# Optimization experiments

Hardware: AMD Instinct MI355X
Metric: run time of the kernel (lower is better)

## Reference

```python
"""One inference step (DEPTH layers) of a hybrid streaming encoder with parallel head groups.

Each layer: pre-RMSNorm -> one combined input projection whose columns are split into
  * head group A: forgetting attention (FoX): 8 heads x 64, QK-norm, per-head forget gate,
    logit[t,s] += sum_{s<j<=t} log f[j], causal per frame, output gated by SiLU(gate_a)
  * head group B: S5 diagonal complex SSM: 32 channel groups of 16, each driving a 64-dim
    complex state (ZOH, associative scan), y = Re(C x) + D u, GELU + half-GLU, gated by SiLU(gate_s)
-> concatenation of both groups -> one output projection -> residual add.
16 learned meta tokens are prepended to the new streams (group i) and dropped from y_prompt.

Inputs:
  x_prompt (BATCH, SEQ, D_MODEL), x_sample (DEC_BATCH, DEC_SEQ, D_MODEL)
  cache_k, cache_v   (DEPTH, DEC_BATCH, PAST_LEN, N_HEADS, HEAD_DIM)  QK-normed keys / values
  cache_logf         (DEPTH, DEC_BATCH, PAST_LEN, N_HEADS)            log forget value per row
  state_s5_re/_im    (DEPTH, DEC_BATCH, N_SSM_GROUPS, SSM_STATE)      S5 complex state
  + weights.
Output tuple:
  y_prompt          (BATCH, SEQ, D_MODEL)
  y_sample          (DEC_BATCH, DEC_SEQ, D_MODEL)
  new_k_prompt      (DEPTH, BATCH, N_META+SEQ, N_HEADS, HEAD_DIM)
  new_v_prompt      (DEPTH, BATCH, N_META+SEQ, N_HEADS, HEAD_DIM)
  new_logf_prompt   (DEPTH, BATCH, N_META+SEQ, N_HEADS)
  new_s5_re_prompt  (DEPTH, BATCH, N_SSM_GROUPS, SSM_STATE)
  new_s5_im_prompt  (DEPTH, BATCH, N_SSM_GROUPS, SSM_STATE)
  new_k_sample      (DEPTH, DEC_BATCH, DEC_SEQ, N_HEADS, HEAD_DIM)
  new_v_sample      (DEPTH, DEC_BATCH, DEC_SEQ, N_HEADS, HEAD_DIM)
  new_logf_sample   (DEPTH, DEC_BATCH, DEC_SEQ, N_HEADS)
  new_s5_re_sample  (DEPTH, DEC_BATCH, N_SSM_GROUPS, SSM_STATE)
  new_s5_im_sample  (DEPTH, DEC_BATCH, N_SSM_GROUPS, SSM_STATE)
"""
import math
import jax, jax.numpy as jnp
from jax import lax

D_MODEL = 1024
BATCH = 2
SEQ = 16384
DEPTH = 1
DEC_BATCH = 32
DEC_SEQ = 16
PAST_LEN = 1024

N_META = 16
N_HEADS = 8
HEAD_DIM = 64
D_ATT = N_HEADS * HEAD_DIM
SSM_GROUP = 16
D_SSM = 512
N_SSM_GROUPS = D_SSM // SSM_GROUP
SSM_STATE = 64
D_MIX = D_ATT + D_SSM
Q_BLOCK = 128
EPS = 1e-6
NEG_INF = -1e30
D_IN = 3 * D_ATT + N_HEADS + D_ATT + 2 * D_SSM
SPLITS = (D_ATT, 2 * D_ATT, 3 * D_ATT, 3 * D_ATT + N_HEADS, 4 * D_ATT + N_HEADS,
          4 * D_ATT + N_HEADS + D_SSM)


def rms_norm(x, g):
    xf = x.astype(jnp.float32)
    y = xf * lax.rsqrt(jnp.mean(xf * xf, axis=-1, keepdims=True) + EPS)
    return (y * g.astype(jnp.float32)).astype(x.dtype)


def mixer_inputs(x, norm_g, w_in, b_f, q_norm_g, k_norm_g):
    bsz, L = x.shape[0], x.shape[1]
    z = rms_norm(x, norm_g) @ w_in
    q, k, v, f_logit, gate_a, u, gate_s = jnp.split(z, SPLITS, axis=-1)
    q = rms_norm(q.reshape(bsz, L, N_HEADS, HEAD_DIM), q_norm_g)
    k = rms_norm(k.reshape(bsz, L, N_HEADS, HEAD_DIM), k_norm_g)
    v = v.reshape(bsz, L, N_HEADS, HEAD_DIM)
    logf = jax.nn.log_sigmoid(f_logit.astype(jnp.float32) + b_f.astype(jnp.float32))
    u = u.reshape(bsz, L, N_SSM_GROUPS, SSM_GROUP)
    return q, k, v, logf, gate_a, u, gate_s


def fox_attend(q, k, v, cum_q, cum_k, q_pos):
    s = jnp.einsum('bthd,bshd->bhts', q, k, preferred_element_type=jnp.float32) * (HEAD_DIM ** -0.5)
    bias = jnp.swapaxes(cum_q, 1, 2)[:, :, :, None] - jnp.swapaxes(cum_k, 1, 2)[:, :, None, :]
    mask = jnp.arange(k.shape[1])[None, :] <= q_pos[:, None]
    p = jax.nn.softmax(jnp.where(mask, s + bias, NEG_INF), axis=-1)
    return jnp.einsum('bhts,bshd->bthd', p.astype(v.dtype), v)


def fox_prompt(q, k, v, logf):
    bsz, L = q.shape[0], q.shape[1]
    n_blk = -(-L // Q_BLOCK)
    pad = n_blk * Q_BLOCK - L
    cum = jnp.cumsum(logf, axis=1)
    q_p = jnp.pad(q, ((0, 0), (0, pad), (0, 0), (0, 0)))
    cum_p = jnp.pad(cum, ((0, 0), (0, pad), (0, 0)))

    def one_block(i):
        start = i * Q_BLOCK
        qb = lax.dynamic_slice_in_dim(q_p, start, Q_BLOCK, axis=1)
        cb = lax.dynamic_slice_in_dim(cum_p, start, Q_BLOCK, axis=1)
        return fox_attend(qb, k, v, cb, cum, start + jnp.arange(Q_BLOCK))

    out = lax.map(one_block, jnp.arange(n_blk))
    out = jnp.moveaxis(out, 0, 1).reshape(bsz, n_blk * Q_BLOCK, N_HEADS, HEAD_DIM)
    return out[:, :L]


def fox_sample(q, k, v, logf, cache_k, cache_v, cache_logf):
    past = cache_k.shape[1]
    T = q.shape[1]
    k_all = jnp.concatenate([cache_k.astype(k.dtype), k], axis=1)
    v_all = jnp.concatenate([cache_v.astype(v.dtype), v], axis=1)
    cum = jnp.cumsum(jnp.concatenate([cache_logf.astype(jnp.float32), logf], axis=1), axis=1)
    return fox_attend(q, k_all, v_all, cum[:, past:], cum, past + jnp.arange(T))


def s5_scan(u, x0, a_re, a_im, log_dt, b_re, b_im, c_re, c_im, d):
    f32 = jnp.float32
    A = lax.complex(a_re.astype(f32), a_im.astype(f32))
    dt = jnp.exp(log_dt.astype(f32))[:, None]
    a_bar = jnp.exp(A * dt)
    b_bar = ((a_bar - 1.0) / A)[..., None] * lax.complex(b_re.astype(f32), b_im.astype(f32))
    c = lax.complex(c_re.astype(f32), c_im.astype(f32))
    uf = u.astype(f32)
    bu = jnp.einsum('gph,blgh->blgp', b_bar, uf)
    a_seq = jnp.broadcast_to(a_bar, bu.shape)

    def combine(left, right):
        a1, b1 = left
        a2, b2 = right
        return a2 * a1, a2 * b1 + b2

    a_cum, xs = lax.associative_scan(combine, (a_seq, bu), axis=1)
    xs = xs + a_cum * x0[:, None]
    y = jnp.einsum('ghp,blgp->blgh', c, xs).real + d.astype(f32) * uf
    return y, xs[:, -1]


def mixer_output(att, gate_a, ys, gate_s, w_glu, b_glu, w_out):
    bsz, L = att.shape[0], att.shape[1]
    att = att.reshape(bsz, L, D_ATT) * jax.nn.silu(gate_a)
    z = jax.nn.gelu(ys.reshape(bsz, L, D_SSM)).astype(gate_s.dtype)
    s5 = z * jax.nn.sigmoid(z @ w_glu + b_glu) * jax.nn.silu(gate_s)
    return jnp.concatenate([att, s5], axis=-1) @ w_out


def setup_inputs(seed: int = 0) -> dict:
    key = jax.random.key(seed)
    ks = jax.random.split(key, 24)
    f32 = jnp.float32

    def nrm(k, shape, s):
        return s * jax.random.normal(k, shape, f32)

    G, P = N_SSM_GROUPS, SSM_STATE
    return {
        'x_prompt': nrm(ks[0], (BATCH, SEQ, D_MODEL), 1.0),
        'x_sample': nrm(ks[1], (DEC_BATCH, DEC_SEQ, D_MODEL), 1.0),
        'cache_k': nrm(ks[2], (DEPTH, DEC_BATCH, PAST_LEN, N_HEADS, HEAD_DIM), 1.0),
        'cache_v': nrm(ks[3], (DEPTH, DEC_BATCH, PAST_LEN, N_HEADS, HEAD_DIM), 1.0),
        'cache_logf': jax.nn.log_sigmoid(2.5 + jax.random.normal(ks[4], (DEPTH, DEC_BATCH, PAST_LEN, N_HEADS), f32)),
        'state_s5_re': nrm(ks[5], (DEPTH, DEC_BATCH, G, P), 0.1),
        'state_s5_im': nrm(ks[6], (DEPTH, DEC_BATCH, G, P), 0.1),
        'meta_tokens': nrm(ks[7], (N_META, D_MODEL), 1.0),
        'norm_g': 1.0 + nrm(ks[8], (DEPTH, D_MODEL), 0.02),
        'w_in': nrm(ks[9], (DEPTH, D_MODEL, D_IN), D_MODEL ** -0.5),
        'b_f': jax.random.uniform(ks[10], (DEPTH, N_HEADS), f32, 1.0, 4.0),
        'q_norm_g': 1.0 + nrm(ks[11], (DEPTH, HEAD_DIM), 0.02),
        'k_norm_g': 1.0 + nrm(ks[12], (DEPTH, HEAD_DIM), 0.02),
        's5_a_re': -0.5 + nrm(ks[13], (DEPTH, G, P), 0.01),
        's5_a_im': math.pi * jnp.arange(P, dtype=f32) + nrm(ks[14], (DEPTH, G, P), 0.01),
        's5_log_dt': jax.random.uniform(ks[15], (DEPTH, G), f32, math.log(1e-3), math.log(1e-1)),
        's5_b_re': nrm(ks[16], (DEPTH, G, P, SSM_GROUP), (2 * SSM_GROUP) ** -0.5),
        's5_b_im': nrm(ks[17], (DEPTH, G, P, SSM_GROUP), (2 * SSM_GROUP) ** -0.5),
        's5_c_re': nrm(ks[18], (DEPTH, G, SSM_GROUP, P), (2 * P) ** -0.5),
        's5_c_im': nrm(ks[19], (DEPTH, G, SSM_GROUP, P), (2 * P) ** -0.5),
        's5_d': nrm(ks[20], (DEPTH, G, SSM_GROUP), 1.0),
        'w_glu': nrm(ks[21], (DEPTH, D_SSM, D_SSM), D_SSM ** -0.5),
        'b_glu': nrm(ks[22], (DEPTH, D_SSM), 0.01),
        'w_out': nrm(ks[23], (DEPTH, D_MIX, D_MODEL), D_MIX ** -0.5),
    }


def reference(x_prompt, x_sample, cache_k, cache_v, cache_logf, state_s5_re, state_s5_im,
              meta_tokens, norm_g, w_in, b_f, q_norm_g, k_norm_g, s5_a_re, s5_a_im, s5_log_dt,
              s5_b_re, s5_b_im, s5_c_re, s5_c_im, s5_d, w_glu, b_glu, w_out):
    bp = x_prompt.shape[0]
    meta = jnp.broadcast_to(meta_tokens.astype(x_prompt.dtype)[None], (bp, N_META, D_MODEL))
    hp = jnp.concatenate([meta, x_prompt], axis=1)
    hs = x_sample
    kp, vp, fp, srp, sip = [], [], [], [], []
    kss, vss, fss, srs, sis = [], [], [], [], []
    for l in range(DEPTH):
        proj = (norm_g[l], w_in[l], b_f[l], q_norm_g[l], k_norm_g[l])
        ssm = (s5_a_re[l], s5_a_im[l], s5_log_dt[l], s5_b_re[l], s5_b_im[l],
               s5_c_re[l], s5_c_im[l], s5_d[l])
        outp = (w_glu[l], b_glu[l], w_out[l])

        q, k, v, logf, ga, u, gs = mixer_inputs(hp, *proj)
        att = fox_prompt(q, k, v, logf)
        x0 = jnp.zeros((bp, N_SSM_GROUPS, SSM_STATE), jnp.complex64)
        ys, xl = s5_scan(u, x0, *ssm)
        hp = hp + mixer_output(att, ga, ys, gs, *outp)
        kp.append(k); vp.append(v); fp.append(logf)
        srp.append(xl.real); sip.append(xl.imag)

        q, k, v, logf, ga, u, gs = mixer_inputs(hs, *proj)
        att = fox_sample(q, k, v, logf, cache_k[l], cache_v[l], cache_logf[l])
        x0 = lax.complex(state_s5_re[l].astype(jnp.float32), state_s5_im[l].astype(jnp.float32))
        ys, xl = s5_scan(u, x0, *ssm)
        hs = hs + mixer_output(att, ga, ys, gs, *outp)
        kss.append(k); vss.append(v); fss.append(logf)
        srs.append(xl.real); sis.append(xl.imag)

    y_prompt = hp[:, N_META:]
    y_sample = hs
    new_k_prompt = jnp.stack(kp)
    new_v_prompt = jnp.stack(vp)
    new_logf_prompt = jnp.stack(fp)
    new_s5_re_prompt = jnp.stack(srp)
    new_s5_im_prompt = jnp.stack(sip)
    new_k_sample = jnp.stack(kss)
    new_v_sample = jnp.stack(vss)
    new_logf_sample = jnp.stack(fss)
    new_s5_re_sample = jnp.stack(srs)
    new_s5_im_sample = jnp.stack(sis)
    return (y_prompt, y_sample, new_k_prompt, new_v_prompt, new_logf_prompt,
            new_s5_re_prompt, new_s5_im_prompt, new_k_sample, new_v_sample,
            new_logf_sample, new_s5_re_sample, new_s5_im_sample)
```

## Files before the change

### kernel.hip

```cpp
#include <hip/hip_runtime.h>
#include <stdint.h>
#include <cstdio>

typedef _Float16 h16;
typedef _Float16 h16x8 __attribute__((ext_vector_type(8)));
typedef _Float16 h16x4 __attribute__((ext_vector_type(4)));
typedef float f32x4 __attribute__((ext_vector_type(4)));
#define LAS __attribute__((address_space(3)))

constexpr int DM = 1024, NB = 2, SEQ = 16384, NMETA = 16, LSEQ = SEQ + NMETA, DB = 32, DS = 16, PAST = 1024;
constexpr int NH = 8, HD = 64, DATT = 512, DSSM = 512, NG = 32, SG = 16, NST = 64, DIN = 3080;
constexpr int PADF = 240, LP = 16640;
constexpr int MP = NB * LP;
constexpr int MS = DB * DS;
constexpr int MT = MP + MS;
constexpr int NCH = LP / 64;
constexpr float EPS = 1e-6f;
constexpr int NWAVES = 8, NTHREADS = 512;

constexpr size_t O_YP = 0;
constexpr size_t O_YS = O_YP + (size_t)NB * SEQ * DM;
constexpr size_t O_KP = O_YS + (size_t)DB * DS * DM;
constexpr size_t O_VP = O_KP + (size_t)NB * LSEQ * DATT;
constexpr size_t O_FP = O_VP + (size_t)NB * LSEQ * DATT;
// ... 103 lines not shown
            const unsigned tg = og / nx;
            if (og + 1u == (tg + 1u) * nx) xb_add(&bar[XB_TOPGEN], 1u);
            else XB_SPIN(xb_ld(&bar[XB_TOPGEN]) == tg, bar);
            __builtin_amdgcn_fence(__ATOMIC_ACQUIRE, "agent");
            xb_add(&bar[XB_XGEN(b.x)], 1u);
            asm volatile("s_waitcnt vmcnt(0)" ::: "memory");
        } else {
            XB_SPIN(xb_ld(&bar[XB_XGEN(b.x)]) == gen, bar);
            __builtin_amdgcn_fence(__ATOMIC_ACQUIRE, "agent");
            asm volatile("s_waitcnt vmcnt(0)" ::: "memory");
        }
    }
    __syncthreads();
}

struct Args { const float* in[24]; float* out; unsigned char* ws; };
struct Ctx {
    int tid, lane, wave, vcu, G, gw, NGW;
    const float *xp, *xs, *ck, *cv, *clf, *sre, *sim, *meta, *ng, *win, *bf, *gq, *gk, *are, *aim, *ldt, *bre, *bim, *cre, *cim, *dd, *wglu, *bglu, *wout;
    float* out;
    h16 *WINT, *WGLUT, *WOUTT, *XN, *GA, *U, *GS, *Z, *MIX;
    h16 *Q16, *K16, *V16;
    float *LOGF; double *CUM, *CUMS, *ANCH; float2 *ABAR, *BBAR, *SEND, *XST, *POW; float* WSC; h16 *T1, *T2, *CMF; char *KBT, *NEG1; unsigned* ctl;
};

__device__ __forceinline__ bool row_prompt(int R, int& b, int& t) { if (R >= MP) return false; b = R / LP; t = (R % LP) - PADF; return t >= 0; }

__device__ __forceinline__ void p0_transpose_item(const float* W, int K, int ldw, h16* WT, int k0, int n0, int c0, float* scr, int lane) {
#pragma unroll 8
    for (int i = 0; i < 32; ++i) { const int kk = 2 * i + (lane >> 5); scr[kk * 33 + (lane & 31)] = W[(size_t)(k0 + kk) * ldw + c0 + (lane & 31)]; }
    LDS_WAIT();
    const int c = lane & 7;
#pragma unroll
    for (int j = 0; j < 4; ++j) { const int n = (lane >> 3) + 8 * j; const float* s = scr + (8 * c) * 33 + n;
        h16x8 o = {(h16)s[0 * 33], (h16)s[1 * 33], (h16)s[2 * 33], (h16)s[3 * 33], (h16)s[4 * 33], (h16)s[5 * 33], (h16)s[6 * 33], (h16)s[7 * 33]};
        *(h16x8*)(WT + (size_t)(n0 + n) * K + k0 + 8 * c) = o; }
    LDS_WAIT();
}
__device__ __forceinline__ void p0_tables(const Ctx& C, int idx) {
    const int g = idx >> 6, p = idx & 63;
    const double dt = exp((double)C.ldt[g]), ar = (double)C.are[idx], ai = (double)C.aim[idx];
    const double mag = exp(ar * dt), abr = mag * cos(ai * dt), abi = mag * sin(ai * dt);
    C.ABAR[idx] = make_float2((float)abr, (float)abi);
    { const double m64 = exp(64.0 * ar * dt); C.ABAR[NG * NST + idx] = make_float2((float)(m64 * cos(64.0 * ai * dt)), (float)(m64 * sin(64.0 * ai * dt))); }
    { const double m16 = exp(16.0 * ar * dt); C.ABAR[2 * NG * NST + idx] = make_float2((float)(m16 * cos(16.0 * ai * dt)), (float)(m16 * sin(16.0 * ai * dt))); }
    if (p == 0) C.WSC[g] = (float)exp2(floor(log2(dt)));
    const double den = ar * ar + ai * ai, nr = abr - 1.0, ni = abi;
    const double cr = (nr * ar + ni * ai) / den, ci = (ni * ar - nr * ai) / den;
    for (int h = 0; h < 16; ++h) {
        const double br = (double)C.bre[idx * 16 + h], bi = (double)C.bim[idx * 16 + h];
        C.BBAR[idx * 16 + h] = make_float2((float)(cr * br - ci * bi), (float)(cr * bi + ci * br));
    }
}
__device__ __forceinline__ void p0_row(const Ctx& C, int R, const float* wf) {
    const int lane = C.lane;
    const float* src = nullptr; float* olf = nullptr;
    if (R < MP) { const int b = R / LP, i = R % LP, t = i - PADF;
        if (t >= 0) { src = (t < NMETA) ? C.meta + (size_t)t * DM : C.xp + ((size_t)b * SEQ + (t - NMETA)) * DM; olf = C.out + O_FP + ((size_t)b * LSEQ + t) * NH; } }
    else { const int r = R - MP; src = C.xs + (size_t)r * DM; olf = C.out + O_FS + (size_t)r * NH; }
    uint2* xo = (uint2*)(C.XN + (size_t)R * DM);
    if (!src) {
#pragma unroll
        for (int j = 0; j < 4; ++j) xo[lane + 64 * j] = make_uint2(0u, 0u);
        if (lane < 8) C.LOGF[(size_t)R * 8 + lane] = 0.f;
        return;
    }
    float4 v[4]; float ss = 0.f;
#pragma unroll
    for (int j = 0; j < 4; ++j) { v[j] = ((const float4*)src)[lane + 64 * j]; ss += v[j].x * v[j].x + v[j].y * v[j].y + v[j].z * v[j].z + v[j].w * v[j].w; }
    ss = wave_sum(ss);
    const float rstd = 1.0f / sqrtf(ss * (1.0f / DM) + EPS);
    float fl[8];
#pragma unroll
    for (int h = 0; h < 8; ++h) fl[h] = 0.f;
#pragma unroll
    for (int j = 0; j < 4; ++j) {
        const float4 gv = ((const float4*)C.ng)[lane + 64 * j];
        v[j].x *= rstd * gv.x; v[j].y *= rstd * gv.y; v[j].z *= rstd * gv.z; v[j].w *= rstd * gv.w;
        h16x4 o = {(h16)v[j].x, (h16)v[j].y, (h16)v[j].z, (h16)v[j].w};
        xo[lane + 64 * j] = __builtin_bit_cast(uint2, o);
#pragma unroll
        for (int h = 0; h < 8; ++h) { const float4 w = *(const float4*)&wf[h * 1024 + 4 * (lane + 64 * j)]; fl[h] += v[j].x * w.x + v[j].y * w.y + v[j].z * w.z + v[j].w * w.w; }
    }
    float mine = 0.f;
#pragma unroll
    for (int h = 0; h < 8; ++h) { const float s = wave_sum(fl[h]); if (lane == h) mine = s; }
    if (lane < 8) {
        const float x = mine + C.bf[lane];
        const float lf = fminf(x, 0.f) - log1pf(expf(-fabsf(x)));
        C.LOGF[(size_t)R * 8 + lane] = lf; olf[lane] = lf;
    }
}
__device__ __forceinline__ void phase0(const Ctx& C, unsigned char* lds) {
    float* wf = (float*)lds;
    float* scr = (float*)(lds + 32768 + C.wave * 8448);
    for (int i = C.tid; i < 8192; i += NTHREADS) { const int k = i >> 3, h = i & 7; wf[h * 1024 + k] = C.win[(size_t)k * DIN + 1536 + h]; }
    __syncthreads();
    constexpr int I_IN = 16 * 96, I_GLU = 8 * 16, I_OUT = 16 * 32;
    for (int it = C.gw; it < I_IN + I_GLU + I_OUT; it += C.NGW) {
        int r = it;
        if (r < I_IN) { const int kb = r / 96, nb = r % 96, n0 = 32 * nb;
            const int T = n0 >> 8, bj = (n0 >> 7) & 1, wc = (n0 >> 5) & 3, sec = T >> 1;
            const int c0 = (sec < 3 ? 512 * sec : 512 * sec + 8) + 256 * (T & 1) + 64 * wc + 32 * bj;
            p0_transpose_item(C.win, 1024, DIN, C.WINT, 64 * kb, n0, c0, scr, C.lane); continue; } r -= I_IN;
        if (r < I_GLU) { const int kb = r / 16, nb = r % 16; p0_transpose_item(C.wglu, 512, 512, C.WGLUT, 64 * kb, 32 * nb, 32 * nb, scr, C.lane); continue; } r -= I_GLU;
        { const int kb = r / 32, nb = r % 32; p0_transpose_item(C.wout, 1024, 1024, C.WOUTT, 64 * kb, 32 * nb, 32 * nb, scr, C.lane); }
    }
    for (int it = C.vcu * NTHREADS + C.tid; it < NG * 65 * NST; it += C.G * NTHREADS) {
        const int p = it & 63, n = (it >> 6) % 65, g = it / (65 * 64);
        const double dt = exp((double)C.ldt[g]), e = (double)n * dt, m = exp(e * (double)C.are[g * 64 + p]), th = e * (double)C.aim[g * 64 + p];
        C.POW[it] = make_float2((float)(m * cos(th)), (float)(m * sin(th)));
    }
    { const int gt = C.vcu * NTHREADS + C.tid; if (gt < NG * NST) p0_tables(C, gt); if (gt < 16) *(uint4*)(C.NEG1 + gt * 16) = make_uint4(0xBC00BC00u, 0x0000BC00u, 0u, 0u); }
    for (int R = C.gw; R < MT; R += C.NGW) p0_row(C, R, wf);
}

__device__ __forceinline__ void split3(float x, unsigned& w0, unsigned& w1) {
    const h16 a = (h16)x; const float r1 = x - (float)a; const h16 b = (h16)r1; const float r2 = r1 - (float)b; const h16 c = (h16)r2;
    w0 = (unsigned)__builtin_bit_cast(unsigned short, a) | ((unsigned)__builtin_bit_cast(unsigned short, b) << 16); w1 = (unsigned)__builtin_bit_cast(unsigned short, c);
}
__device__ __forceinline__ void cum_prompt_wg(const Ctx& C, unsigned char* lds, int b, int h) {
    double* part = (double*)lds;
    const size_t base = (size_t)b * LP; const int bh = b * 8 + h;
    for (int vt = C.tid; vt < 520; vt += NTHREADS) { double s = 0.0; for (int i = 0; i < 32; ++i) s += (double)C.LOGF[(base + 32 * vt + i) * 8 + h]; part[vt] = s; }
    __syncthreads();
    if (C.tid == 0) { double r = 0.0; for (int i = 0; i < 520; ++i) { const double t = part[i]; part[i] = r; r += t; } part[520] = r; }
    __syncthreads();
    const unsigned short negbig = __builtin_bit_cast(unsigned short, (h16)-60000.0f);
    for (int vt = C.tid; vt < 520; vt += NTHREADS) {
        double r = part[vt]; const int tau = vt >> 1; const double A = part[2 * tau];
        if ((vt & 1) == 0) C.ANCH[bh * 264 + tau] = A;
        for (int i = 0; i < 32; ++i) {
            const int row = 32 * vt + i; r += (double)C.LOGF[(base + row) * 8 + h]; C.CUM[(base + row) * 8 + h] = r;
            unsigned w0, w1; split3((float)((A - r) * 1.4426950408889634), w0, w1);
            if (row < PADF) { w0 = negbig; w1 = 0u; }
            *(uint4*)(C.KBT + (((size_t)bh * 260 + tau) * 64 + (row & 63)) * 16) = make_uint4(w0, w1 | 0x3C000000u, 0x3C003C00u, 0u);
        }
    }
    if (C.tid == 0) C.ANCH[bh * 264 + 260] = part[520];
    __syncthreads();
}
__device__ __forceinline__ void cum_sample_wave(const Ctx& C, int item) {
    const int sb = item >> 3, h = item & 7;
    if (C.lane != 0) return;
    double r = 0.0;
    for (int s = 0; s < PAST + DS; ++s) {
        const float v = (s < PAST) ? C.clf[((size_t)sb * PAST + s) * NH + h] : C.LOGF[((size_t)MP + sb * DS + (s - PAST)) * 8 + h];
        r += (double)v; C.CUMS[((size_t)sb * (PAST + DS) + s) * 8 + h] = r;
    }
}

constexpr float C2 = 0.125f * 1.4426950408889634f;
namespace pg8 {
#define PG8_LAS __attribute__((address_space(3)))
constexpr int BM = 256, BK = 64, HALF = 128, HTB = HALF * BK * 2  , STAGE_BYTES = 8 * HTB, NXCD = 8, WGM = 8;

__host__ __device__ __forceinline__ int lds_byte(int r, int c) { const int st = (r >> 4) * 2 + (c >> 5), rr = r & 15, cc = c & 31, ob = rr * 64 + cc * 2; return st * 1024 + (ob ^ (((ob >> 9) & 1) << 5)); }
__host__ __device__ __forceinline__ void stage_rc(int b, int& R, int& C) { const int st = b / 1024, sb = b % 1024, swz = sb ^ (((sb >> 9) & 1) << 5); R = (st >> 1) * 16 + swz / 64; C = (st & 1) * 32 + (swz % 64) / 2; }
__host__ __device__ __forceinline__ int perm32(int rho) { const int n = rho >> 4, i = rho & 15; return 8 * (i >> 2) + 4 * n + (i & 3); }
struct Unit { int pm, pn; };
struct Gemm { const h16* A; const h16* Bt; int M, N, K; };

struct StaticOrder {
    int nM, nN, nwg, G, c;
    __host__ __device__ void init(int M, int N, int G_, int c_) { nM = M / BM; nN = N / BM; nwg = nM * nN; G = G_; c = c_; }
    __host__ __device__ bool next(int i, Unit& u) const {
        const long L = (long)i * G + c; if (L >= nwg) return false;
        int wgid = (int)L; { const int q = nwg / NXCD, r = nwg % NXCD, xcd = wgid % NXCD, off = wgid / NXCD; wgid = (xcd < r ? xcd * (q + 1) : r * (q + 1) + (xcd - r) * q) + off; }
        const int nig = WGM * nN, gid = wgid / nig, fm = gid * WGM, gsz = (nM - fm) < WGM ? (nM - fm) : WGM;
        u.pm = fm + ((wgid % nig) % gsz); u.pn = (wgid % nig) / gsz; return true;
    }
    __device__ __forceinline__ void a_ready(const Unit&) const {}
    __device__ __forceinline__ void done(const Unit&) const {}
};

template <class Epi, class Sched, bool ALIGN_EPI = false, bool SP2 = false>
__device__ __forceinline__ void gemm_phase(PG8_LAS unsigned char* lds, const Gemm g, const Sched& S, const Epi& E) {
    int tid_ = threadIdx.x; asm volatile("" : "+v"(tid_));
    const int tid = tid_, wid = __builtin_amdgcn_readfirstlane(tid >> 6), lane = tid & 63, wr = wid >> 2, wc = wid & 3, fr = lane & 15, fq = lane >> 4;
    const int K = g.K, nt = K / BK;
    unsigned voffA[2], voffB[2];
#pragma unroll
    for (int i = 0; i < 2; ++i) { int R, C; stage_rc(tid * 16 + i * 8192, R, C); const int Rb = Epi::PERM ? ((R & ~31) + perm32(R & 31)) : R;
        voffA[i] = (unsigned)(R * K + C) * 2u; voffB[i] = (unsigned)(Rb * K + C) * 2u; }
    const size_t kstep = (size_t)(BK * 2);
    const size_t hstep = (size_t)HALF * K * 2;
    const size_t tstep = 2 * hstep;
    const unsigned ldsw = (unsigned)wid * 1024u;
    const int aoff = lds_byte(wr * 64 + fr, fq * 8), boff = lds_byte(wc * 32 + fr, fq * 8);
#define PG8_SA(b, h) (((b) * 2 + (h)) * HTB)
#define PG8_SB(b, h) ((4 + (b) * 2 + (h)) * HTB)
#define PG8_STAGE(bufoff, gbase, voff) do { _Pragma("unroll") for (int _i = 0; _i < 2; ++_i) \
        __builtin_amdgcn_global_load_lds((const unsigned*)((const char*)(gbase) + (voff)[_i]), (PG8_LAS unsigned*)(lds + (bufoff) + ldsw + _i * 8192), 16, 0, 0); } while (0)
#define PG8_LDA(dst, b, h) do { _Pragma("unroll") for (int m = 0; m < 4; ++m) _Pragma("unroll") for (int k = 0; k < 2; ++k) dst[m][k] = *(const PG8_LAS h16x8*)(lds + PG8_SA(b, h) + aoff + m * 2048 + k * 1024); } while (0)
#define PG8_LDB(dst, b, h) do { _Pragma("unroll") for (int n = 0; n < 2; ++n) _Pragma("unroll") for (int k = 0; k < 2; ++k) dst[n][k] = *(const PG8_LAS h16x8*)(lds + PG8_SB(b, h) + boff + n * 2048 + k * 1024); } while (0)
#define PG8_MMA(ai, bj, At, Bt) do { __builtin_amdgcn_s_setprio(1); _Pragma("unroll") for (int m = 0; m < 4; ++m) _Pragma("unroll") for (int n = 0; n < 2; ++n) _Pragma("unroll") for (int k = 0; k < 2; ++k) \
        acc[ai][bj][m][n] = __builtin_amdgcn_mfma_f32_16x16x32_f16(Bt[n][k], At[m][k], acc[ai][bj][m][n], 0, 0, 0); __builtin_amdgcn_s_setprio(0); } while (0)
#define PG8_WAIT_V(n) asm volatile("s_waitcnt vmcnt(" #n ")" ::: "memory")
#define PG8_WAIT_L(n) asm volatile("s_waitcnt lgkmcnt(" #n ")" ::: "memory")
#define PG8_BAR __builtin_amdgcn_s_barrier()
#define PG8_SCHED __builtin_amdgcn_sched_barrier(0)
    Unit cur, nxt; int ui = 0;
// ... 509 lines not shown
        if (g == 0) sc[c16] = scale_; \
        LDS_WAIT(); \
        { const f32x4 s0_ = *(const f32x4*)&sc[0], s1_ = *(const f32x4*)&sc[4], s2_ = *(const f32x4*)&sc[8], s3_ = *(const f32x4*)&sc[12]; \
          _Pragma("unroll") for (int i = 0; i < 4; ++i) { o[i] *= s0_[i]; o[4 + i] *= s1_[i]; o[8 + i] *= s2_[i]; o[12 + i] *= s3_[i]; } } \
        _Pragma("unroll") for (int kk = 0; kk < 16; ++kk) { \
            const f32x4 p0_ = *(const f32x4*)&pt[kk * 16], p1_ = *(const f32x4*)&pt[kk * 16 + 4], p2_ = *(const f32x4*)&pt[kk * 16 + 8], p3_ = *(const f32x4*)&pt[kk * 16 + 12]; const float v_ = VR[kk]; \
            _Pragma("unroll") for (int i = 0; i < 4; ++i) { o[i] += p0_[i] * v_; o[4 + i] += p1_[i] * v_; o[8 + i] += p2_[i] * v_; o[12 + i] += p3_[i] * v_; } \
            if ((kk & 1) == 1) { asm volatile("" : "+v"(o[0]), "+v"(o[1]), "+v"(o[2]), "+v"(o[3]), "+v"(o[4]), "+v"(o[5]), "+v"(o[6]), "+v"(o[7]), "+v"(o[8]), "+v"(o[9]), "+v"(o[10]), "+v"(o[11]), "+v"(o[12]), "+v"(o[13]), "+v"(o[14]), "+v"(o[15])); __builtin_amdgcn_sched_barrier(0); } } \
        LDS_WAIT(); } while (0)
    const unsigned cbytes = (unsigned)((PAST * NH - h) * HD * 4);
    const __amdgpu_buffer_rsrc_t rk = __builtin_amdgcn_make_buffer_rsrc((void*)(C.ck + ((size_t)sb * PAST * NH + h) * HD), 0, cbytes, 0x00020000);
    const __amdgpu_buffer_rsrc_t rv = __builtin_amdgcn_make_buffer_rsrc((void*)(C.cv + ((size_t)sb * PAST * NH + h) * HD), 0, cbytes, 0x00020000);
    const __amdgpu_buffer_rsrc_t rk16 = __builtin_amdgcn_make_buffer_rsrc((void*)(C.K16 + Rq * 512 + h * 64), 0, 16 * 512 * 2, 0x00020000);
    const __amdgpu_buffer_rsrc_t rv16 = __builtin_amdgcn_make_buffer_rsrc((void*)(C.V16 + Rq * 512 + h * 64), 0, 16 * 512 * 2, 0x00020000);
    const unsigned kvo = (unsigned)((c16 * NH * HD + 8 * g) * 4), kvo16 = (unsigned)((c16 * 512 + 8 * g) * 2);
    typedef unsigned u32x4_t __attribute__((ext_vector_type(4)));
    float4 kr[4]; float vr[16];
#define SAMPLE_LOADK(KR, t) do { if ((t) < PAST / 16) { const unsigned so_ = (unsigned)(t) * (16u * NH * HD * 4u); \
            KR[0] = __builtin_bit_cast(float4, __builtin_amdgcn_raw_buffer_load_b128(rk, kvo, so_, 0)); KR[1] = __builtin_bit_cast(float4, __builtin_amdgcn_raw_buffer_load_b128(rk, kvo + 16, so_, 0)); \
            KR[2] = __builtin_bit_cast(float4, __builtin_amdgcn_raw_buffer_load_b128(rk, kvo + 128, so_, 0)); KR[3] = __builtin_bit_cast(float4, __builtin_amdgcn_raw_buffer_load_b128(rk, kvo + 144, so_, 0)); } \
        else { const h16x8 a_ = __builtin_bit_cast(h16x8, __builtin_amdgcn_raw_buffer_load_b128(rk16, kvo16, 0, 0)), b_ = __builtin_bit_cast(h16x8, __builtin_amdgcn_raw_buffer_load_b128(rk16, kvo16 + 64, 0, 0)); \
            KR[0] = make_float4((float)a_[0], (float)a_[1], (float)a_[2], (float)a_[3]); KR[1] = make_float4((float)a_[4], (float)a_[5], (float)a_[6], (float)a_[7]); \
            KR[2] = make_float4((float)b_[0], (float)b_[1], (float)b_[2], (float)b_[3]); KR[3] = make_float4((float)b_[4], (float)b_[5], (float)b_[6], (float)b_[7]); } } while (0)
#define SAMPLE_LOADV(VR, t) do { if ((t) < PAST / 16) { const unsigned so_ = (unsigned)(t) * (16u * NH * HD * 4u); \
            _Pragma("unroll") for (int kk = 0; kk < 16; ++kk) VR[kk] = __builtin_bit_cast(float, __builtin_amdgcn_raw_buffer_load_b32(rv, lane * 4, so_ + kk * (NH * HD * 4), 0)); } \
        else { _Pragma("unroll") for (int kk = 0; kk < 16; ++kk) VR[kk] = (float)__builtin_bit_cast(h16, __builtin_amdgcn_raw_buffer_load_b16(rv16, lane * 2, kk * 1024, 0)); } } while (0)
    SAMPLE_LOADK(kr, 0); SAMPLE_LOADV(vr, 0);
#pragma clang loop unroll(disable)
    for (int t = 0; t <= PAST / 16; ++t) {
        const h16x8 ka0 = {(h16)kr[0].x, (h16)kr[0].y, (h16)kr[0].z, (h16)kr[0].w, (h16)kr[1].x, (h16)kr[1].y, (h16)kr[1].z, (h16)kr[1].w};
        const h16x8 ka1 = {(h16)kr[2].x, (h16)kr[2].y, (h16)kr[2].z, (h16)kr[2].w, (h16)kr[3].x, (h16)kr[3].y, (h16)kr[3].z, (h16)kr[3].w};
        __builtin_amdgcn_sched_barrier(0);
        if (t < PAST / 16) SAMPLE_LOADK(kr, t + 1);
        __builtin_amdgcn_sched_barrier(0);
        SAMPLE_TILE(ka0, ka1, vr, t, (t == PAST / 16));
        __builtin_amdgcn_sched_barrier(0);
        if (t < PAST / 16) SAMPLE_LOADV(vr, t + 1);
        __builtin_amdgcn_sched_barrier(0);
    }
#undef SAMPLE_TILE
#undef SAMPLE_LOADK
#undef SAMPLE_LOADV
    float l = l_run; l += __shfl_xor(l, 16); l += __shfl_xor(l, 32);
    if (g == 0) sc[c16] = __builtin_amdgcn_rcpf(l);
    LDS_WAIT();
#pragma unroll
    for (int q2 = 0; q2 < 16; ++q2) dk[q2 * 64 + lane] = o[q2] * sc[q2];
    LDS_WAIT();
#pragma clang loop unroll(disable)
    for (int q2 = 0; q2 < 16; ++q2) { const float ga = (float)C.GA[(Rq + q2) * 512 + h * 64 + lane]; C.MIX[(Rq + q2) * 1024 + h * 64 + lane] = (h16)(dk[q2 * 64 + lane] * siluf_(ga)); }
    LDS_WAIT();
}

__device__ __forceinline__ void ssm_tables_b(const Ctx& C) {
    const int gt = C.gw * 64 + C.lane, NT_ = C.NGW * 64;
    for (int it = gt; it < NG * 32 * 8 * 64; it += NT_) {
        const int lane = it & 63, nb = (it >> 6) & 7, kk = (it >> 9) & 31, g = it >> 14, kq = lane >> 4;
        const int s = 2 * kk + (kq >> 1), h0 = 8 * (kq & 1), pp = 16 * nb + (lane & 15), p = pp >> 1, part = pp & 1;
        const float2 pw = C.POW[((size_t)g * 65 + (63 - s)) * NST + p]; const float inv = 1.0f / C.WSC[g];
        h16x8 o;
#pragma unroll
        for (int j = 0; j < 8; ++j) { const float2 bb = C.BBAR[(g * 64 + p) * 16 + h0 + j]; o[j] = (h16)(inv * (part ? pw.x * bb.y + pw.y * bb.x : pw.x * bb.x - pw.y * bb.y)); }
        *(h16x8*)(C.T1 + (size_t)it * 8) = o;
    }
    for (int it = gt; it < NG * 32 * 64; it += NT_) {
        const int lane = it & 63, kk = (it >> 6) & 31, g = it >> 11, kq = lane >> 4, lag = 2 * kk + (kq >> 1), h0 = 8 * (kq & 1), hp = lane & 15;
        float acc[8];
#pragma unroll
        for (int j = 0; j < 8; ++j) acc[j] = 0.f;
        for (int p = 0; p < NST; ++p) {
            const float2 pw = C.POW[((size_t)g * 65 + lag) * NST + p]; const float cr = C.cre[((size_t)g * 16 + hp) * 64 + p], ci = C.cim[((size_t)g * 16 + hp) * 64 + p];
            const float er = cr * pw.x - ci * pw.y, ei = cr * pw.y + ci * pw.x;
#pragma unroll
            for (int j = 0; j < 8; ++j) { const float2 bb = C.BBAR[(g * 64 + p) * 16 + h0 + j]; acc[j] += er * bb.x - ei * bb.y; }
        }
        const float inv = 1.0f / C.WSC[g]; h16x8 o;
#pragma unroll
        for (int j = 0; j < 8; ++j) o[j] = (h16)(acc[j] * inv);
        *(h16x8*)(C.T2 + (size_t)it * 8) = o;
    }
    for (int it = gt; it < NG * 4 * 64; it += NT_) {
        const int lane = it & 63, kk = (it >> 6) & 3, g = it >> 8, kq = lane >> 4, hp = lane & 15;
        h16x8 o;
#pragma unroll
        for (int j = 0; j < 8; ++j) { const int pp = 32 * kk + 8 * kq + j, p = pp >> 1; o[j] = (h16)((pp & 1) ? -C.cim[((size_t)g * 16 + hp) * 64 + p] : C.cre[((size_t)g * 16 + hp) * 64 + p]); }
        *(h16x8*)(C.CMF + (size_t)it * 8) = o;
    }
}
__device__ __forceinline__ void ssm_send_item(const Ctx& C, int item) {
    int lane_ = C.lane; asm volatile("" : "+v"(lane_));
    const int lane = lane_, r16 = lane & 15, kq = lane >> 4, g = item & 31, cb = item >> 5;
    const bool samp = cb >= 33;
    f32x4 acc[8];
#pragma unroll
    for (int nb = 0; nb < 8; ++nb) acc[nb] = (f32x4){0.f, 0.f, 0.f, 0.f};
    const int cg = cb * 16 + r16; const bool valid = samp || cg < NB * NCH;
    const h16* arow = samp ? C.U + ((size_t)MP + (size_t)((cb - 33) * 16 + r16) * DS) * 512 + g * 16 + 8 * (kq & 1) - (size_t)48 * 512
                           : C.U + (size_t)(valid ? cg : 0) * 64 * 512 + g * 16 + 8 * (kq & 1);
    const h16* t1 = C.T1 + (size_t)g * (32 * 8 * 64 * 8) + lane * 8;
#pragma clang loop unroll_count(2)
    for (int kk = 0; kk < 32; ++kk) {
        const int s = 2 * kk + (kq >> 1);
        h16x8 a = {0, 0, 0, 0, 0, 0, 0, 0};
        if (valid && (!samp || s >= 48)) a = *(const h16x8*)(arow + (size_t)s * 512);
#pragma unroll
        for (int nb = 0; nb < 8; ++nb) { const h16x8 b = *(const h16x8*)(t1 + (size_t)(kk * 8 + nb) * 512); acc[nb] = __builtin_amdgcn_mfma_f32_16x16x32_f16(a, b, acc[nb], 0, 0, 0); }
    }
    const float ws = C.WSC[g];
#pragma unroll
    for (int nb = 0; nb < 8; ++nb)
#pragma unroll
        for (int e = 0; e < 4; ++e) {
            const int pp = 16 * nb + r16; const float v = acc[nb][e] * ws;
            if (!samp) { const int c = cb * 16 + 4 * kq + e; if (c < NB * NCH) ((float*)C.SEND)[((size_t)c * NG + g) * 128 + pp] = v; }
            else { const int sbi = (cb - 33) * 16 + 4 * kq + e, p = pp >> 1; const size_t si = ((size_t)sbi * NG + g) * NST + p;
                const float x0r = C.sre[si], x0i = C.sim[si]; const float2 a16 = C.ABAR[2 * NG * NST + g * 64 + p];
                if (pp & 1) C.out[O_SIS + si] = v + a16.x * x0i + a16.y * x0r; else C.out[O_SRS + si] = v + a16.x * x0r - a16.y * x0i; }
        }
}
__device__ __forceinline__ void ssm_carry_thread(const Ctx& C, int gt) {
    const int b = gt >> 11, gp = gt & 2047;
    const float2 a = C.ABAR[NG * NST + gp];
    float xr = 0.f, xi = 0.f;
    static_assert(NCH % 26 == 0, "carry scan batches");
#pragma clang loop unroll(disable)
    for (int c0 = 0; c0 < NCH; c0 += 26) {
        float2 s[26];
#pragma unroll
        for (int j = 0; j < 26; ++j) s[j] = C.SEND[((size_t)(b * NCH + c0 + j)) * (NG * NST) + gp];
#pragma unroll
        for (int j = 0; j < 26; ++j) {
            C.XST[((size_t)(b * NCH + c0 + j)) * (NG * NST) + gp] = make_float2(xr, xi);
            const float nr = a.x * xr - a.y * xi + s[j].x, ni = a.x * xi + a.y * xr + s[j].y; xr = nr; xi = ni;
        }
    }
    C.out[O_SRP + (size_t)b * NG * NST + gp] = xr; C.out[O_SIP + (size_t)b * NG * NST + gp] = xi;
}
__device__ __forceinline__ void ssm_out_wg(const Ctx& C, unsigned char* lds) {
    int lane_ = C.lane; asm volatile("" : "+v"(lane_));
    const int lane = lane_, r16 = lane & 15, kq = lane >> 4;
// ... 36 lines not shown
                h16x8 xa;
                xa[0] = (h16)(w0.x * xa0.x - w0.y * xa0.y); xa[1] = (h16)(w0.x * xa0.y + w0.y * xa0.x); xa[2] = (h16)(w0.z * xa0.z - w0.w * xa0.w); xa[3] = (h16)(w0.z * xa0.w + w0.w * xa0.z);
                xa[4] = (h16)(w1.x * xa1.x - w1.y * xa1.y); xa[5] = (h16)(w1.x * xa1.y + w1.y * xa1.x); xa[6] = (h16)(w1.z * xa1.z - w1.w * xa1.w); xa[7] = (h16)(w1.z * xa1.w + w1.w * xa1.z);
                accC = __builtin_amdgcn_mfma_f32_16x16x32_f16(xa, *(const LAS h16x8*)(cml + kk * 1024), accC, 0, 0, 0);
            }
#pragma clang loop unroll_count(4)
            for (int kk = 0; kk < 8 * (r + 1); ++kk) {
                const h16x8 a = *(const h16x8*)(ut + (64 + t - 2 * kk - (kq >> 1)) * 16 + 8 * (kq & 1));
                accT = __builtin_amdgcn_mfma_f32_16x16x32_f16(a, *(const LAS h16x8*)(t2l + kk * 1024), accT, 0, 0, 0);
            }
#pragma unroll
            for (int e = 0; e < 4; ++e) {
                const int te = 16 * r + 4 * kq + e;
                const float u = (float)ut[(64 + te) * 16 + r16];
                const float y = accC[e] + ws * accT[e] + dcoef * u;
                const float z = y * sigmoidf_(1.5957691216057308f * (y + 0.044715f * y * y * y));
                if (!samp || te >= 48) C.Z[(rowbase + te) * 512 + g * 16 + r16] = (h16)z;
            }
        }
        LDS_WAIT();
    }
  }
}

__global__ void __launch_bounds__(NTHREADS, 2) mk_fwd(Args args) {
    extern __shared__ __attribute__((aligned(16))) unsigned char lds[];
    Ctx C;
    C.tid = threadIdx.x; C.lane = C.tid & 63; C.wave = __builtin_amdgcn_readfirstlane(C.tid >> 6);
    C.G = gridDim.x; { const int bx = blockIdx.x; C.vcu = (C.G % 8 == 0) ? (bx % 8) * (C.G / 8) + bx / 8 : bx; }
    C.gw = C.vcu * NWAVES + C.wave; C.NGW = C.G * NWAVES;
    C.xp = args.in[0]; C.xs = args.in[1]; C.ck = args.in[2]; C.cv = args.in[3]; C.clf = args.in[4]; C.sre = args.in[5]; C.sim = args.in[6]; C.meta = args.in[7];
    C.ng = args.in[8]; C.win = args.in[9]; C.bf = args.in[10]; C.gq = args.in[11]; C.gk = args.in[12]; C.are = args.in[13]; C.aim = args.in[14]; C.ldt = args.in[15];
    C.bre = args.in[16]; C.bim = args.in[17]; C.cre = args.in[18]; C.cim = args.in[19]; C.dd = args.in[20]; C.wglu = args.in[21]; C.bglu = args.in[22]; C.wout = args.in[23];
    C.out = args.out; unsigned char* ws = args.ws;
    C.WINT = (h16*)(ws + WS_WINT); C.WGLUT = (h16*)(ws + WS_WGLUT); C.WOUTT = (h16*)(ws + WS_WOUTT); C.XN = (h16*)(ws + WS_XN);
    C.LOGF = (float*)(ws + WS_LOGF); C.CUM = (double*)(ws + WS_CUM); C.CUMS = (double*)(ws + WS_CUMS); C.Q16 = (h16*)(ws + WS_Q); C.K16 = (h16*)(ws + WS_K); C.V16 = (h16*)(ws + WS_V);
    C.GA = (h16*)(ws + WS_GA); C.U = (h16*)(ws + WS_U); C.GS = (h16*)(ws + WS_GS); C.Z = (h16*)(ws + WS_Z); C.MIX = (h16*)(ws + WS_MIX);
    C.ABAR = (float2*)(ws + WS_ABAR); C.BBAR = (float2*)(ws + WS_BBAR); C.SEND = (float2*)(ws + WS_SEND); C.XST = (float2*)(ws + WS_XST);
    C.ANCH = (double*)(ws + WS_ANCH); C.KBT = (char*)(ws + WS_KBT); C.NEG1 = (char*)(ws + WS_NEG1); C.ctl = (unsigned*)(ws + WS_CTL);
    C.POW = (float2*)(ws + WS_POW); C.WSC = (float*)(ws + WS_WSC); C.T1 = (h16*)(ws + WS_T1); C.T2 = (h16*)(ws + WS_T2); C.CMF = (h16*)(ws + WS_CMF);

    for (int u = C.tid; u < (LDS_BYTES - LDSCTL_OFF) / 4; u += NTHREADS) ((LAS unsigned*)((LAS unsigned char*)lds + LDSCTL_OFF))[u] = 0u;
    __syncthreads();
    XcdBarrier bar = xcd_barrier_post((unsigned*)(ws + WS_CTL) + CW_BAR, (volatile LAS unsigned*)((LAS unsigned char*)lds + MISC_OFF) + 8);

#ifndef RPH
#define RPH -1
#endif
#define REP(k) for (int rep_ = 0; rep_ < ((RPH) == (k) ? 2 : 1); ++rep_)
    REP(0) {
    phase0(C, lds);
    xcd_barrier(bar); }
    REP(1) {
    if (C.vcu < NB * NH) cum_prompt_wg(C, lds, C.vcu >> 3, C.vcu & 7);
    for (int it = C.gw; it < DB * NH; it += C.NGW) cum_sample_wave(C, it);
    ssm_tables_b(C);
    { pg8::Gemm g{C.XN, C.WINT, MT, 3072, 1024}; pg8::StaticOrder S; S.init(MT, 3072, C.G, (int)blockIdx.x);
      EpiInProj E{C.Q16, C.out, C.gq, C.gk};
      pg8::gemm_phase<EpiInProj, pg8::StaticOrder, true, true>((PG8_LAS unsigned char*)lds, g, S, E); }
    xcd_barrier(bar); }
    REP(2) {
    for (int it = C.gw; it < 35 * NG; it += C.NGW) ssm_send_item(C, it);
    xcd_barrier(bar); }
    REP(3) {
    attn_prompt_phase(C, lds, rep_ * 128);
    xcd_barrier(bar); }
    REP(4) {
    ssm_out_wg(C, lds);
    xcd_barrier(bar); }
    REP(5) {
    { pg8::Gemm g{C.Z, C.WGLUT, MT, 512, 512}; OutOrder S; S.init(130 * 256, 512, C.G, (int)blockIdx.x);
      EpiGluT E{C.Z, C.GS, C.bglu, C.MIX};
      pg8::gemm_phase<EpiGluT, OutOrder, true, true>((PG8_LAS unsigned char*)lds, g, S, E); }
    xcd_barrier(bar); }
    REP(6) {
    { pg8::Gemm g{C.MIX, C.WOUTT, MT, 1024, 1024}; OutOrder S; S.init(130 * 256, 1024, C.G, (int)blockIdx.x);
      EpiOutT E{C.xp, C.xs, C.out};
      pg8::gemm_phase<EpiOutT, OutOrder, true, true>((PG8_LAS unsigned char*)lds, g, S, E); }
    if ((RPH) == 6) xcd_barrier(bar); }
}

extern "C" void kernel_launch(void* const* d_in, const int* in_sizes, int n_in, void* d_out, int out_size, void* d_ws, size_t ws_size, hipStream_t stream) {
    static int grid = 0;
    if (grid == 0) {
        if (n_in != 24 || (size_t)out_size != O_END || ws_size < WS_END) { fprintf(stderr, "kernel_launch: unexpected sizes n_in %d out %d ws %zu (need %zu)\n", n_in, out_size, ws_size, (size_t)WS_END); grid = -1; return; }
        int dev = 0, cus = 0, per_cu = 0;
        if (hipGetDevice(&dev) != hipSuccess || hipDeviceGetAttribute(&cus, hipDeviceAttributeMultiprocessorCount, dev) != hipSuccess) { grid = -1; return; }
        if (hipFuncSetAttribute((const void*)mk_fwd, hipFuncAttributeMaxDynamicSharedMemorySize, LDS_BYTES) != hipSuccess) { fprintf(stderr, "kernel_launch: hipFuncSetAttribute failed\n"); grid = -1; return; }
        if (hipOccupancyMaxActiveBlocksPerMultiprocessor(&per_cu, (const void*)mk_fwd, NTHREADS, LDS_BYTES) != hipSuccess || per_cu < 1) { fprintf(stderr, "kernel_launch: occupancy query says %d blocks per CU\n", per_cu); grid = -1; (void)hipGetLastError(); return; }
        grid = cus;
    }
    if (grid < 0) return;
    if (hipMemsetAsync((char*)d_ws + WS_CTL, 0, CTL_ZERO_BYTES, stream) != hipSuccess) return;
    Args a{};
    for (int i = 0; i < 24; ++i) a.in[i] = (const float*)d_in[i];
    a.out = (float*)d_out; a.ws = (unsigned char*)d_ws;
    hipLaunchKernelGGL(mk_fwd, dim3(grid), dim3(NTHREADS), LDS_BYTES, stream, a);
}
```

Measured before the change: 1.279 ms.

## Prefetch rows in norm loop, parallelize sample cumsum, rebalance table work across phases

In phase 0 the row-normalization loop now loads the next row's input before processing the current one, so global load latency overlaps compute. The sample log-forget cumulative sum changes from a single-lane serial loop to a 64-lane shuffle scan. The cumulative-sum jobs move to workgroups chosen to avoid the first ones, and the T2 SSM table build moves from phase 1 into phase 2 after the send items, rebalancing load between barriers. This costs extra registers for the prefetched row and changes which workgroups carry extra work.

```diff
diff --git a/kernel.hip b/kernel.hip
--- a/kernel.hip
+++ b/kernel.hip
@@ -179,22 +179,25 @@
         C.BBAR[idx * 16 + h] = make_float2((float)(cr * br - ci * bi), (float)(cr * bi + ci * br));
     }
 }
-__device__ __forceinline__ void p0_row(const Ctx& C, int R, const float* wf) {
+__device__ __forceinline__ const float* p0_row_src(const Ctx& C, int R) {
+    if (R < MP) { const int b = R / LP, t = R % LP - PADF; return t < 0 ? nullptr : (t < NMETA) ? C.meta + (size_t)t * DM : C.xp + ((size_t)b * SEQ + (t - NMETA)) * DM; }
+    return C.xs + (size_t)(R - MP) * DM;
+}
+__device__ __forceinline__ void p0_row(const Ctx& C, int R, bool has, float4 (&v)[4], const float* wf) {
     const int lane = C.lane;
-    const float* src = nullptr; float* olf = nullptr;
-    if (R < MP) { const int b = R / LP, i = R % LP, t = i - PADF;
-        if (t >= 0) { src = (t < NMETA) ? C.meta + (size_t)t * DM : C.xp + ((size_t)b * SEQ + (t - NMETA)) * DM; olf = C.out + O_FP + ((size_t)b * LSEQ + t) * NH; } }
-    else { const int r = R - MP; src = C.xs + (size_t)r * DM; olf = C.out + O_FS + (size_t)r * NH; }
+    float* olf = nullptr;
+    if (R < MP) { const int b = R / LP, t = R % LP - PADF; if (t >= 0) olf = C.out + O_FP + ((size_t)b * LSEQ + t) * NH; }
+    else olf = C.out + O_FS + (size_t)(R - MP) * NH;
     uint2* xo = (uint2*)(C.XN + (size_t)R * DM);
-    if (!src) {
+    if (!has) {
 #pragma unroll
         for (int j = 0; j < 4; ++j) xo[lane + 64 * j] = make_uint2(0u, 0u);
         if (lane < 8) C.LOGF[(size_t)R * 8 + lane] = 0.f;
         return;
     }
-    float4 v[4]; float ss = 0.f;
-#pragma unroll
-    for (int j = 0; j < 4; ++j) { v[j] = ((const float4*)src)[lane + 64 * j]; ss += v[j].x * v[j].x + v[j].y * v[j].y + v[j].z * v[j].z + v[j].w * v[j].w; }
+    float ss = 0.f;
+#pragma unroll
+    for (int j = 0; j < 4; ++j) ss += v[j].x * v[j].x + v[j].y * v[j].y + v[j].z * v[j].z + v[j].w * v[j].w;
     ss = wave_sum(ss);
     const float rstd = 1.0f / sqrtf(ss * (1.0f / DM) + EPS);
     float fl[8];
@@ -239,7 +242,19 @@
         C.POW[it] = make_float2((float)(m * cos(th)), (float)(m * sin(th)));
     }
     { const int gt = C.vcu * NTHREADS + C.tid; if (gt < NG * NST) p0_tables(C, gt); if (gt < 16) *(uint4*)(C.NEG1 + gt * 16) = make_uint4(0xBC00BC00u, 0x0000BC00u, 0u, 0u); }
-    for (int R = C.gw; R < MT; R += C.NGW) p0_row(C, R, wf);
+    { float4 nx[4]; int Rn = C.gw; const float* sn = p0_row_src(C, Rn);
+#pragma unroll
+      for (int j = 0; j < 4; ++j) nx[j] = sn ? ((const float4*)sn)[C.lane + 64 * j] : make_float4(0.f, 0.f, 0.f, 0.f);
+      while (Rn < MT) {
+          const int R = Rn; const bool has = sn != nullptr; float4 v[4];
+#pragma unroll
+          for (int j = 0; j < 4; ++j) v[j] = nx[j];
+          Rn += C.NGW; sn = Rn < MT ? p0_row_src(C, Rn) : nullptr;
+          if (sn) {
+#pragma unroll
+              for (int j = 0; j < 4; ++j) nx[j] = ((const float4*)sn)[C.lane + 64 * j]; }
+          p0_row(C, R, has, v, wf);
+      } }
 }
 
 __device__ __forceinline__ void split3(float x, unsigned& w0, unsigned& w1) {
@@ -268,13 +283,17 @@
     __syncthreads();
 }
 __device__ __forceinline__ void cum_sample_wave(const Ctx& C, int item) {
-    const int sb = item >> 3, h = item & 7;
-    if (C.lane != 0) return;
-    double r = 0.0;
-    for (int s = 0; s < PAST + DS; ++s) {
-        const float v = (s < PAST) ? C.clf[((size_t)sb * PAST + s) * NH + h] : C.LOGF[((size_t)MP + sb * DS + (s - PAST)) * 8 + h];
-        r += (double)v; C.CUMS[((size_t)sb * (PAST + DS) + s) * 8 + h] = r;
-    }
+    const int sb = item >> 3, h = item & 7, lane = C.lane, s0 = lane * 17;
+    float v[17]; double loc = 0.0;
+#pragma unroll
+    for (int j = 0; j < 17; ++j) { const int s = s0 + j;
+        v[j] = s < PAST ? C.clf[((size_t)sb * PAST + s) * NH + h] : s < PAST + DS ? C.LOGF[((size_t)MP + sb * DS + (s - PAST)) * 8 + h] : 0.f; loc += (double)v[j]; }
+    double incl = loc;
+#pragma unroll
+    for (int o = 1; o < 64; o <<= 1) { const double t = __shfl_up(incl, o); if (lane >= o) incl += t; }
+    double r = incl - loc;
+#pragma unroll
+    for (int j = 0; j < 17; ++j) { const int s = s0 + j; r += (double)v[j]; if (s < PAST + DS) C.CUMS[((size_t)sb * (PAST + DS) + s) * 8 + h] = r; }
 }
 
 constexpr float C2 = 0.125f * 1.4426950408889634f;
@@ -890,8 +909,9 @@
     LDS_WAIT();
 }
 
-__device__ __forceinline__ void ssm_tables_b(const Ctx& C) {
+__device__ __forceinline__ void ssm_tables_b(const Ctx& C, bool doT1, bool doT2) {
     const int gt = C.gw * 64 + C.lane, NT_ = C.NGW * 64;
+  if (doT1) {
     for (int it = gt; it < NG * 32 * 8 * 64; it += NT_) {
         const int lane = it & 63, nb = (it >> 6) & 7, kk = (it >> 9) & 31, g = it >> 14, kq = lane >> 4;
         const int s = 2 * kk + (kq >> 1), h0 = 8 * (kq & 1), pp = 16 * nb + (lane & 15), p = pp >> 1, part = pp & 1;
@@ -901,11 +921,14 @@
         for (int j = 0; j < 8; ++j) { const float2 bb = C.BBAR[(g * 64 + p) * 16 + h0 + j]; o[j] = (h16)(inv * (part ? pw.x * bb.y + pw.y * bb.x : pw.x * bb.x - pw.y * bb.y)); }
         *(h16x8*)(C.T1 + (size_t)it * 8) = o;
     }
+  }
+  if (doT2) {
     for (int it = gt; it < NG * 32 * 64; it += NT_) {
         const int lane = it & 63, kk = (it >> 6) & 31, g = it >> 11, kq = lane >> 4, lag = 2 * kk + (kq >> 1), h0 = 8 * (kq & 1), hp = lane & 15;
         float acc[8];
 #pragma unroll
         for (int j = 0; j < 8; ++j) acc[j] = 0.f;
+#pragma clang loop unroll_count(4)
         for (int p = 0; p < NST; ++p) {
             const float2 pw = C.POW[((size_t)g * 65 + lag) * NST + p]; const float cr = C.cre[((size_t)g * 16 + hp) * 64 + p], ci = C.cim[((size_t)g * 16 + hp) * 64 + p];
             const float er = cr * pw.x - ci * pw.y, ei = cr * pw.y + ci * pw.x;
@@ -917,6 +940,8 @@
         for (int j = 0; j < 8; ++j) o[j] = (h16)(acc[j] * inv);
         *(h16x8*)(C.T2 + (size_t)it * 8) = o;
     }
+  }
+  if (doT1) {
     for (int it = gt; it < NG * 4 * 64; it += NT_) {
         const int lane = it & 63, kk = (it >> 6) & 3, g = it >> 8, kq = lane >> 4, hp = lane & 15;
         h16x8 o;
@@ -924,6 +949,7 @@
         for (int j = 0; j < 8; ++j) { const int pp = 32 * kk + 8 * kq + j, p = pp >> 1; o[j] = (h16)((pp & 1) ? -C.cim[((size_t)g * 16 + hp) * 64 + p] : C.cre[((size_t)g * 16 + hp) * 64 + p]); }
         *(h16x8*)(C.CMF + (size_t)it * 8) = o;
     }
+  }
 }
 __device__ __forceinline__ void ssm_send_item(const Ctx& C, int item) {
     int lane_ = C.lane; asm volatile("" : "+v"(lane_));
@@ -1066,15 +1092,18 @@
     phase0(C, lds);
     xcd_barrier(bar); }
     REP(1) {
-    if (C.vcu < NB * NH) cum_prompt_wg(C, lds, C.vcu >> 3, C.vcu & 7);
-    for (int it = C.gw; it < DB * NH; it += C.NGW) cum_sample_wave(C, it);
-    ssm_tables_b(C);
+    { const int bx = (int)blockIdx.x;
+      if (C.G >= 128) { if (bx >= 64 && bx < 64 + NB * NH) cum_prompt_wg(C, lds, (bx - 64) >> 3, (bx - 64) & 7);
+                        if (bx >= 96 && bx < 128) cum_sample_wave(C, (bx - 96) * NWAVES + C.wave); }
+      else { for (int j = bx; j < NB * NH; j += C.G) cum_prompt_wg(C, lds, j >> 3, j & 7); for (int it = C.gw; it < DB * NH; it += C.NGW) cum_sample_wave(C, it); } }
+    ssm_tables_b(C, true, false);
     { pg8::Gemm g{C.XN, C.WINT, MT, 3072, 1024}; pg8::StaticOrder S; S.init(MT, 3072, C.G, (int)blockIdx.x);
       EpiInProj E{C.Q16, C.out, C.gq, C.gk};
       pg8::gemm_phase<EpiInProj, pg8::StaticOrder, true, true>((PG8_LAS unsigned char*)lds, g, S, E); }
     xcd_barrier(bar); }
     REP(2) {
     for (int it = C.gw; it < 35 * NG; it += C.NGW) ssm_send_item(C, it);
+    ssm_tables_b(C, false, true);
     xcd_barrier(bar); }
     REP(3) {
     attn_prompt_phase(C, lds, rep_ * 128);
```

Measured after the change: 1.085 ms. -15.1%, faster.
